# Kernel optimization log

Hardware: AMD Instinct MI355X
Metric: run time of the kernel (lower is better)

## Reference

```python
import math
import jax
import jax.numpy as jnp
from jax import lax

D_MODEL = 2048
BATCH = 1
SEQ = 8192
DEPTH = 2

GRID_W = 64
CTX_LEN = 256
HEAD_DIM = 128
ROPE_THETA = 10000.0
EPS = 1e-6
NEG_INF = -1e30
Q_BLOCK = 128
N_MOD = 6

A_HEADS = D_MODEL // (2 * HEAD_DIM)
A_SUB = HEAD_DIM // 2
B_HEADS = D_MODEL // (2 * HEAD_DIM)
B_KV_HEADS = B_HEADS // 4
C_HEADS = D_MODEL // (2 * HEAD_DIM)
C_KV_HEADS = C_HEADS // 4
C_WINDOW = 128
C_BAND_SIDE = -(-C_WINDOW // Q_BLOCK)
D_HEADS = D_MODEL // (2 * HEAD_DIM)
NA_KH = 8
NA_KW = 16
D_FF = 5632
CONV_W = 3
N_EVEN = (DEPTH + 1) // 2
N_ODD = DEPTH // 2

EVEN_SIZES = (A_HEADS * 2 * A_SUB, A_HEADS * 2 * A_SUB, A_HEADS * HEAD_DIM,
              B_HEADS * HEAD_DIM, B_KV_HEADS * HEAD_DIM, B_KV_HEADS * HEAD_DIM)
ODD_SIZES = (C_HEADS * HEAD_DIM, C_KV_HEADS * HEAD_DIM, C_KV_HEADS * HEAD_DIM,
             D_HEADS * HEAD_DIM, D_HEADS * HEAD_DIM, D_HEADS * HEAD_DIM)
IN_WIDTH = sum(EVEN_SIZES)
MIX_WIDTH = (A_HEADS + B_HEADS) * HEAD_DIM


def rms_norm(x, g):
    xf = x.astype(jnp.float32)
    y = xf * lax.rsqrt(jnp.mean(xf * xf, axis=-1, keepdims=True) + EPS)
    return (y * g.astype(jnp.float32)).astype(x.dtype)


def modulate(h, shift, scale):
    return h * (1 + scale) + shift


def split_cols(t, sizes):
    parts, off = [], 0
    for s in sizes:
        parts.append(t[..., off:off + s])
        off += s
    return parts


def rope_1d(x, pos):
    half = x.shape[-1] // 2
    freqs = ROPE_THETA ** (-jnp.arange(half, dtype=jnp.float32) / half)
    ang = pos.astype(jnp.float32)[:, None] * freqs[None, :]
    cos = jnp.cos(ang)[:, None, :]
    sin = jnp.sin(ang)[:, None, :]
    xf = x.astype(jnp.float32)
    x1, x2 = xf[..., :half], xf[..., half:]
    return jnp.concatenate([x1 * cos - x2 * sin, x2 * cos + x1 * sin], axis=-1).astype(x.dtype)


def rope_2d(x, rows, cols):
    h = x.shape[-1] // 2
    return jnp.concatenate([rope_1d(x[..., :h], rows), rope_1d(x[..., h:], cols)], axis=-1)


def sweep_query_blocks(fn, q):
    b, s = q.shape[:2]
    nb = s // Q_BLOCK
    qb = jnp.moveaxis(q.reshape((b, nb, Q_BLOCK) + q.shape[2:]), 1, 0)
    o = jnp.moveaxis(lax.map(fn, qb), 0, 1)
    return o.reshape((b, s) + o.shape[3:])


def gqa_attend(q, k, v):
    b, s, hq, d = q.shape
    hkv = k.shape[2]
    qg = q.reshape(b, s, hkv, hq // hkv, d)
    sc = jnp.einsum('bqhgd,bkhd->bhgqk', qg, k).astype(jnp.float32) * (d ** -0.5)
    p = jax.nn.softmax(sc, axis=-1).astype(v.dtype)
    o = jnp.einsum('bhgqk,bkhd->bqhgd', p, v)
    return o.reshape(b, s, hq, v.shape[-1])


def diff_attend(q, k, v, lam):
    sc = jnp.einsum('bqhmd,bkhmd->bhmqk', q, k).astype(jnp.float32) * (q.shape[-1] ** -0.5)
    p = jax.nn.softmax(sc, axis=-1)
    pd = (p[:, :, 0] - lam * p[:, :, 1]).astype(v.dtype)
    return jnp.einsum('bhqk,bkhd->bqhd', pd, v)


def sink_softmax(sc, sink_hg):
    col = jnp.broadcast_to(sink_hg.astype(jnp.float32)[:, :, None, None], sc.shape[:-1] + (1,))
    p = jax.nn.softmax(jnp.concatenate([sc, col], axis=-1), axis=-1)
    return p[..., :-1]


def ctx_sink_attend(q, k, v, sink):
    b, s, hq, d = q.shape
    hkv = k.shape[2]
    g = hq // hkv
    qg = q.reshape(b, s, hkv, g, d)
    sc = jnp.einsum('bqhgd,bkhd->bhgqk', qg, k).astype(jnp.float32) * (d ** -0.5)
    p = sink_softmax(sc, sink.reshape(hkv, g)).astype(v.dtype)
    return jnp.einsum('bhgqk,bkhd->bqhgd', p, v).reshape(b, s, hq, d)


def window_sink_attend(q, k, v, k_ctx, v_ctx, sink):
    b, s, hq, d = q.shape
    hkv = k.shape[2]
    g = hq // hkv
    t = k_ctx.shape[1]
    nb = s // Q_BLOCK
    pad = C_BAND_SIDE * Q_BLOCK
    n_band = 2 * C_BAND_SIDE + 1
    band_len = n_band * Q_BLOCK

    def band(z):
        zp = jnp.pad(z, ((0, 0), (pad, pad), (0, 0), (0, 0)))
        zb = zp.reshape(b, nb + 2 * C_BAND_SIDE, Q_BLOCK, hkv, z.shape[-1])
        return jnp.concatenate([zb[:, j:j + nb] for j in range(n_band)], axis=2)

    kb, vb = band(k), band(v)
    qb = q.reshape(b, nb, Q_BLOCK, hkv, g, d)
    blk = jnp.arange(nb)[:, None, None]
    qpos = blk * Q_BLOCK + jnp.arange(Q_BLOCK)[None, :, None]
    kpos = blk * Q_BLOCK - pad + jnp.arange(band_len)[None, None, :]
    valid = (jnp.abs(qpos - kpos) <= C_WINDOW) & (kpos >= 0) & (kpos < s)
    scale = d ** -0.5
    s_lat = jnp.einsum('bnqhgd,bnkhd->bnhgqk', qb, kb).astype(jnp.float32) * scale
    s_lat = jnp.where(valid[None, :, None, None], s_lat, NEG_INF)
    s_ctx = jnp.einsum('bnqhgd,bkhd->bnhgqk', qb, k_ctx).astype(jnp.float32) * scale
    p = sink_softmax(jnp.concatenate([s_ctx, s_lat], axis=-1), sink.reshape(hkv, g)).astype(v.dtype)
    o = (jnp.einsum('bnhgqk,bkhd->bnqhgd', p[..., :t], v_ctx)
         + jnp.einsum('bnhgqk,bnkhd->bnqhgd', p[..., t:], vb))
    return o.reshape(b, s, hq, d)


def neighbourhood_attend(q, k, v, k_ctx, v_ctx, rpb):
    b, s, h, d = q.shape
    t = k_ctx.shape[1]
    n_rows = s // GRID_W
    kh = min(NA_KH, n_rows)
    qg = q.reshape(b, n_rows, GRID_W, h, d)
    kg = k.reshape(b, n_rows, GRID_W, h, d)
    vg = v.reshape(b, n_rows, GRID_W, h, d)
    r = jnp.arange(n_rows)
    r_start = jnp.clip(r - kh // 2, 0, n_rows - kh)
    row_idx = r_start[:, None] + jnp.arange(kh)[None, :]
    k_rows = kg[:, row_idx]
    v_rows = vg[:, row_idx]
    cq = jnp.arange(GRID_W)
    c_start = jnp.clip(cq - NA_KW // 2, 0, GRID_W - NA_KW)
    col_in = (cq[None, :] >= c_start[:, None]) & (cq[None, :] < c_start[:, None] + NA_KW)
    r_off = row_idx - r[:, None] + (NA_KH - 1)
    c_off = jnp.clip(cq[None, :] - cq[:, None], -(NA_KW - 1), NA_KW - 1) + (NA_KW - 1)
    bias = rpb.astype(jnp.float32)[:, r_off[:, None, :, None], c_off[None, :, None, :]]
    scale = d ** -0.5
    s_win = jnp.einsum('brwhd,brikhd->bhrwik', qg, k_rows).astype(jnp.float32) * scale + bias[None]
    s_win = jnp.where(col_in[None, None, None, :, None, :], s_win, NEG_INF)
    s_win = s_win.reshape(b, h, n_rows, GRID_W, kh * GRID_W)
    s_ctx = jnp.einsum('brwhd,bkhd->bhrwk', qg, k_ctx).astype(jnp.float32) * scale
    p = jax.nn.softmax(jnp.concatenate([s_ctx, s_win], axis=-1), axis=-1).astype(v.dtype)
    p_win = p[..., t:].reshape(b, h, n_rows, GRID_W, kh, GRID_W)
    o = (jnp.einsum('bhrwk,bkhd->brwhd', p[..., :t], v_ctx)
         + jnp.einsum('bhrwik,brikhd->brwhd', p_win, v_rows))
    return o.reshape(b, s, h, d)


def even_layer_mixers(p, pc, rows, cols, qk_a, lam_params, subln_g, qk_b, lam_init, need_ctx):
    b, s, _ = p.shape
    t = pc.shape[1]
    aq, ak, av, bq, bk, bv = split_cols(p, EVEN_SIZES)
    caq, cak, cav, cbq, cbk, cbv = split_cols(pc, EVEN_SIZES)
    lam = (jnp.exp(jnp.sum(lam_params[0] * lam_params[1]).astype(jnp.float32))
           - jnp.exp(jnp.sum(lam_params[2] * lam_params[3]).astype(jnp.float32)) + lam_init)
    aq_l = rope_2d(rms_norm(aq.reshape(b, s, 2 * A_HEADS, A_SUB), qk_a[0]), rows, cols).reshape(b, s, A_HEADS, 2, A_SUB)
    ak_l = rope_2d(rms_norm(ak.reshape(b, s, 2 * A_HEADS, A_SUB), qk_a[1]), rows, cols).reshape(b, s, A_HEADS, 2, A_SUB)
    ak_c = rms_norm(cak.reshape(b, t, A_HEADS, 2, A_SUB), qk_a[1])
    av_c = cav.reshape(b, t, A_HEADS, HEAD_DIM)
    ka_all = jnp.concatenate([ak_c, ak_l], axis=1)
    va_all = jnp.concatenate([av_c, av.reshape(b, s, A_HEADS, HEAD_DIM)], axis=1)
    ya = sweep_query_blocks(lambda qb: diff_attend(qb, ka_all, va_all, lam), aq_l)
    ya = rms_norm(ya, subln_g) * (1.0 - lam_init)
    bq_l = rope_2d(rms_norm(bq.reshape(b, s, B_HEADS, HEAD_DIM), qk_b[0]), rows, cols)
    bk_l = rope_2d(rms_norm(bk.reshape(b, s, B_KV_HEADS, HEAD_DIM), qk_b[1]), rows, cols)
    bk_c = rms_norm(cbk.reshape(b, t, B_KV_HEADS, HEAD_DIM), qk_b[1])
    bv_c = cbv.reshape(b, t, B_KV_HEADS, HEAD_DIM)
    kb_all = jnp.concatenate([bk_c, bk_l], axis=1)
    vb_all = jnp.concatenate([bv_c, bv.reshape(b, s, B_KV_HEADS, HEAD_DIM)], axis=1)
    yb = sweep_query_blocks(lambda qb: gqa_attend(qb, kb_all, vb_all), bq_l)
    y = jnp.concatenate([ya.reshape(b, s, -1), yb.reshape(b, s, -1)], axis=-1)
    yc = None
    if need_ctx:
        aq_c = rms_norm(caq.reshape(b, t, A_HEADS, 2, A_SUB), qk_a[0])
        ya_c = rms_norm(diff_attend(aq_c, ak_c, av_c, lam), subln_g) * (1.0 - lam_init)
        bq_c = rms_norm(cbq.reshape(b, t, B_HEADS, HEAD_DIM), qk_b[0])
        yb_c = gqa_attend(bq_c, bk_c, bv_c)
        yc = jnp.concatenate([ya_c.reshape(b, t, -1), yb_c.reshape(b, t, -1)], axis=-1)
    return y, yc


def odd_layer_mixers(p, pc, rows, cols, qk_c, sink, qk_d, rpb, need_ctx):
    b, s, _ = p.shape
    t = pc.shape[1]
    cq, ck, cv, dq, dk, dv = split_cols(p, ODD_SIZES)
    ccq, cck, ccv, cdq, cdk, cdv = split_cols(pc, ODD_SIZES)
    cq_l = rope_2d(rms_norm(cq.reshape(b, s, C_HEADS, HEAD_DIM), qk_c[0]), rows, cols)
    ck_l = rope_2d(rms_norm(ck.reshape(b, s, C_KV_HEADS, HEAD_DIM), qk_c[1]), rows, cols)
    ck_c = rms_norm(cck.reshape(b, t, C_KV_HEADS, HEAD_DIM), qk_c[1])
    cv_c = ccv.reshape(b, t, C_KV_HEADS, HEAD_DIM)
    yc_lat = window_sink_attend(cq_l, ck_l, cv.reshape(b, s, C_KV_HEADS, HEAD_DIM), ck_c, cv_c, sink)
    dq_l = rms_norm(dq.reshape(b, s, D_HEADS, HEAD_DIM), qk_d[0])
    dk_l = rms_norm(dk.reshape(b, s, D_HEADS, HEAD_DIM), qk_d[1])
    dk_c = rms_norm(cdk.reshape(b, t, D_HEADS, HEAD_DIM), qk_d[1])
    dv_c = cdv.reshape(b, t, D_HEADS, HEAD_DIM)
    yd_lat = neighbourhood_attend(dq_l, dk_l, dv.reshape(b, s, D_HEADS, HEAD_DIM), dk_c, dv_c, rpb)
    y = jnp.concatenate([yc_lat.reshape(b, s, -1), yd_lat.reshape(b, s, -1)], axis=-1)
    yc = None
    if need_ctx:
        cq_c = rms_norm(ccq.reshape(b, t, C_HEADS, HEAD_DIM), qk_c[0])
        yc_c = ctx_sink_attend(cq_c, ck_c, cv_c, sink)
        dq_c = rms_norm(cdq.reshape(b, t, D_HEADS, HEAD_DIM), qk_d[0])
        yd_c = gqa_attend(dq_c, dk_c, dv_c)
        yc = jnp.concatenate([yc_c.reshape(b, t, -1), yd_c.reshape(b, t, -1)], axis=-1)
    return y, yc


def depthwise_conv(u, w, bias):
    s = u.shape[1]
    pad = CONV_W // 2
    up = jnp.pad(u, ((0, 0), (pad, pad), (0, 0)))
    out = bias + up[:, 0:s] * w[0]
# ... rest of the reference not shown
```

## Files before the change

kernel.hip:

```cpp
#include <hip/hip_runtime.h>
#include <hip/hip_cooperative_groups.h>
#include <hip/hip_bf16.h>
#include <cstdio>
#include <cstdint>
#include <cmath>
namespace cg = cooperative_groups;
namespace pg8 {
#define PG8_LAS __attribute__((address_space(3)))
typedef unsigned short bf16_t;
typedef short bf16x8 __attribute__((ext_vector_type(8)));
typedef float f32x4 __attribute__((ext_vector_type(4)));
typedef unsigned u32x4 __attribute__((ext_vector_type(4)));
constexpr int BM = 256, BK = 64, HALF = 128, HTB = HALF * BK * 2  , STAGE_BYTES = 8 * HTB, NXCD = 8, WGM = 4;

__host__ __device__ __forceinline__ int lds_byte(int r, int c) { const int st = (r >> 4) * 2 + (c >> 5), rr = r & 15, cc = c & 31, ob = rr * 64 + cc * 2; return st * 1024 + (ob ^ (((ob >> 9) & 1) << 5)); }
__host__ __device__ __forceinline__ void stage_rc(int b, int& R, int& C) { const int st = b / 1024, sb = b % 1024, swz = sb ^ (((sb >> 9) & 1) << 5); R = (st >> 1) * 16 + swz / 64; C = (st & 1) * 32 + (swz % 64) / 2; }
__host__ __device__ __forceinline__ int perm32(int rho) { const int n = rho >> 4, i = rho & 15; return 8 * (i >> 2) + 4 * n + (i & 3); }

struct Unit { int pm, pn, k0; };
struct Gemm { const bf16_t* A; const bf16_t* Bt; int M, N, K, ld; };

struct StaticOrder {
    int nM, nN, nwg, G, c;
    __host__ __device__ void init(int M, int N, int G_, int c_) { nM = M / BM; nN = N / BM; nwg = nM * nN; G = G_; c = c_; }
    __host__ __device__ bool next(int i, Unit& u) const {
        const long L = (long)i * G + c; if (L >= nwg) return false;
        int wgid = (int)L; { const int q = nwg / NXCD, r = nwg % NXCD, xcd = wgid % NXCD, off = wgid / NXCD; wgid = (xcd < r ? xcd * (q + 1) : r * (q + 1) + (xcd - r) * q) + off; }
        const int nig = WGM * nN, gid = wgid / nig, fm = gid * WGM, gsz = (nM - fm) < WGM ? (nM - fm) : WGM;
        u.pm = fm + ((wgid % nig) % gsz); u.pn = (wgid % nig) / gsz; u.k0 = 0; return true;
    }
    __device__ __forceinline__ void a_ready(const Unit&) const {}
    __device__ __forceinline__ void done(const Unit&) const {}
};

__device__ __forceinline__ unsigned cvt_pk_bf16(float lo, float hi) { unsigned r; asm volatile("v_cvt_pk_bf16_f32 %0, %1, %2" : "=v"(r) : "v"(lo), "v"(hi)); return r; }
typedef float f32x2 __attribute__((ext_vector_type(2)));
__device__ __forceinline__ f32x2 gelu_pk(f32x2 v) {
    const f32x2 av = __builtin_elementwise_abs(v), d = av * 0.2316418882f + 1.0f;
    f32x2 t; t.x = __builtin_amdgcn_rcpf(d.x); t.y = __builtin_amdgcn_rcpf(d.y);
    f32x2 q = t * 0.5307027145f + (-0.7265760135f); q = q * t + 0.7107068705f; q = q * t + (-0.142248368f); q = q * t + 0.127414796f; q = q * t;
    const f32x2 s = (v * v) * (-0.72134752044f);
    f32x2 e; e.x = __builtin_amdgcn_exp2f(s.x); e.y = __builtin_amdgcn_exp2f(s.y);
    const f32x2 m = v * (q * e), r = v - m;
    f32x2 o; o.x = v.x < 0.f ? m.x : r.x; o.y = v.y < 0.f ? m.y : r.y; return o;
}

template <int ACT  > struct EpiBf16 {
    static constexpr bool PERM = true, AFTER_DRAIN = false; static_assert(ACT == 0 || ACT == 1, "EpiBf16: ACT is 0 (none) or 1 (gelu_pk)");
    bf16_t* O; int ldc; const float* bias; int split_cols; size_t split_stride; float scale0;
    __device__ __forceinline__ void operator()(const f32x4 (&acc)[2][2][4][2], const Unit& u, int wr, int wc, int fr, int fq) const {
        const int row0 = u.pm * BM + wr * 64 + fr; int colt = u.pn * BM; bf16_t* base = O;
        float sc = 1.f; if (split_cols) { const int t = colt / split_cols; base += (size_t)t * split_stride; colt -= t * split_cols; if (t == 0) sc = scale0; }
        const int col0 = colt + wc * 32 + 8 * fq, bcol0 = u.pn * BM + wc * 32 + 8 * fq;
        f32x4 bv[2][2];
#pragma unroll
        for (int bj = 0; bj < 2; ++bj)
#pragma unroll
            for (int n = 0; n < 2; ++n) bv[bj][n] = bias ? *(const f32x4*)(bias + bcol0 + bj * HALF + 4 * n) : (f32x4){0.f, 0.f, 0.f, 0.f};
#pragma unroll
        for (int ai = 0; ai < 2; ++ai)
#pragma unroll
            for (int m = 0; m < 4; ++m) { bf16_t* rowp = base + (size_t)(row0 + ai * HALF + m * 16) * ldc + col0;
#pragma unroll
                for (int bj = 0; bj < 2; ++bj) { f32x4 v0 = acc[ai][bj][m][0] + bv[bj][0], v1 = acc[ai][bj][m][1] + bv[bj][1];
                    if (ACT == 1) { f32x2 a = gelu_pk((f32x2){v0[0], v0[1]}), b = gelu_pk((f32x2){v0[2], v0[3]}), c = gelu_pk((f32x2){v1[0], v1[1]}), d = gelu_pk((f32x2){v1[2], v1[3]});
                        v0 = (f32x4){a.x, a.y, b.x, b.y}; v1 = (f32x4){c.x, c.y, d.x, d.y}; }
                    v0 = v0 * sc; v1 = v1 * sc; u32x4 w; w.x = cvt_pk_bf16(v0[0], v0[1]); w.y = cvt_pk_bf16(v0[2], v0[3]); w.z = cvt_pk_bf16(v1[0], v1[1]); w.w = cvt_pk_bf16(v1[2], v1[3]);
                    *(u32x4*)(rowp + bj * HALF) = w; } }
    }
};
typedef unsigned u32x2_t __attribute__((ext_vector_type(2)));
struct EpiGateRes {
    static constexpr bool PERM = false, AFTER_DRAIN = false;
    const float* base_ctx; const float* base_lat; float* out; const float* gate_ctx; const float* gate_lat; int row_off;
    __device__ __forceinline__ void operator()(const f32x4 (&acc)[2][2][4][2], const Unit& u, int wr, int wc, int fr, int fq) const {
        const int grow0 = row_off + u.pm * BM; const bool isctx = grow0 < 256;
        const float* base = isctx ? base_ctx : base_lat; const float* gate = isctx ? gate_ctx : gate_lat;
        const int col0 = u.pn * BM + wc * 32 + 4 * fq;
        f32x4 gv[2][2];
#pragma unroll
        for (int bj = 0; bj < 2; ++bj)
#pragma unroll
            for (int n = 0; n < 2; ++n) gv[bj][n] = *(const f32x4*)(gate + col0 + bj * HALF + n * 16);
#pragma unroll
        for (int ai = 0; ai < 2; ++ai)
#pragma unroll
            for (int m = 0; m < 4; ++m) { const size_t off = (size_t)(grow0 + ai * HALF + wr * 64 + m * 16 + fr) * 2048 + col0;
#pragma unroll
                for (int bj = 0; bj < 2; ++bj)
#pragma unroll
                    for (int n = 0; n < 2; ++n) { const f32x4 b = *(const f32x4*)(base + off + bj * HALF + n * 16);
                        *(f32x4*)(out + off + bj * HALF + n * 16) = b + gv[bj][n] * acc[ai][bj][m][n]; }
                if (m & 1) asm volatile("" ::: "memory"); }
    }
};
struct SplitKOrder {
    int nN, nsub, ksub, G, c;
    __device__ bool next(int i, Unit& u) const { const int L = i * G + c; if (L >= nsub) return false; u.pm = 0; u.pn = L % nN; u.k0 = (L / nN) * ksub; return true; }
    __device__ __forceinline__ void a_ready(const Unit&) const {}
    __device__ __forceinline__ void done(const Unit&) const {}
};
struct EpiGateAtomic {
    static constexpr bool PERM = false, AFTER_DRAIN = false;
    float* out; const float* gate;
    __device__ __forceinline__ void operator()(const f32x4 (&acc)[2][2][4][2], const Unit& u, int wr, int wc, int fr, int fq) const {
        const int col0 = u.pn * BM + wc * 32 + 4 * fq;
#pragma unroll
        for (int bj = 0; bj < 2; ++bj)
#pragma unroll
            for (int n = 0; n < 2; ++n) { const f32x4 gv = *(const f32x4*)(gate + col0 + bj * HALF + n * 16);
#pragma unroll
                for (int ai = 0; ai < 2; ++ai)
#pragma unroll
                    for (int m = 0; m < 4; ++m) { float* o = out + (size_t)(ai * HALF + wr * 64 + m * 16 + fr) * 2048 + col0 + bj * HALF + n * 16; const f32x4 v = gv * acc[ai][bj][m][n];
                        __hip_atomic_fetch_add(o + 0, v.x, __ATOMIC_RELAXED, __HIP_MEMORY_SCOPE_AGENT); __hip_atomic_fetch_add(o + 1, v.y, __ATOMIC_RELAXED, __HIP_MEMORY_SCOPE_AGENT);
                        __hip_atomic_fetch_add(o + 2, v.z, __ATOMIC_RELAXED, __HIP_MEMORY_SCOPE_AGENT); __hip_atomic_fetch_add(o + 3, v.w, __ATOMIC_RELAXED, __HIP_MEMORY_SCOPE_AGENT); } }
    }
};
struct EpiConvGate {
    static constexpr bool PERM = true, AFTER_DRAIN = false;
    bf16_t* A2; bf16_t* U; const float* cw; const float* cb; int row_off;
    __device__ __forceinline__ void operator()(const f32x4 (&acc)[2][2][4][2], const Unit& u, int wr, int wc, int fr, int fq) const {
        const int lane = fq * 16 + fr;
        const int src_prev = fr > 0 ? lane - 1 : lane + 15, src_next = fr < 15 ? lane + 1 : lane - 15;
        const int ch0 = u.pn * 128 + wc * 32 + 8 * fq;
        const size_t urow0 = (size_t)row_off + (size_t)u.pm * BM + wr * 64 + fr;
#pragma unroll
        for (int n = 0; n < 2; ++n) {
            const int ch = ch0 + 4 * n;
            const f32x4 wa0 = *(const f32x4*)(cw + ch), wa1 = *(const f32x4*)(cw + 11264 + ch), wa2 = *(const f32x4*)(cw + 2 * 11264 + ch), ba = *(const f32x4*)(cb + ch);
            const f32x4 wg0 = *(const f32x4*)(cw + 5632 + ch), wg1 = *(const f32x4*)(cw + 11264 + 5632 + ch), wg2 = *(const f32x4*)(cw + 2 * 11264 + 5632 + ch), bg = *(const f32x4*)(cb + 5632 + ch);
#pragma unroll
            for (int ai = 0; ai < 2; ++ai)
#pragma unroll
                for (int m = 0; m < 4; ++m) {
                    const f32x4 ca = acc[ai][0][m][n], cg = acc[ai][1][m][n];
                    const f32x4 pa_src = (m > 0 && fr == 15) ? acc[ai][0][m > 0 ? m - 1 : 0][n] : ca, pg_src = (m > 0 && fr == 15) ? acc[ai][1][m > 0 ? m - 1 : 0][n] : cg;
                    const f32x4 na_src = (m < 3 && fr == 0) ? acc[ai][0][m < 3 ? m + 1 : 3][n] : ca, ng_src = (m < 3 && fr == 0) ? acc[ai][1][m < 3 ? m + 1 : 3][n] : cg;
                    f32x4 pa, pg, na, ng;
#pragma unroll
                    for (int e = 0; e < 4; ++e) { pa[e] = __shfl(pa_src[e], src_prev); pg[e] = __shfl(pg_src[e], src_prev); na[e] = __shfl(na_src[e], src_next); ng[e] = __shfl(ng_src[e], src_next); }
                    const size_t ur = urow0 + ai * HALF + m * 16;
                    const bool deferred = (m == 0 && fr == 0) || (m == 3 && fr == 15);
                    const bool raw = (m == 0 && fr <= 1) || (m == 3 && fr >= 14);
                    if (raw) { u32x2_t w; w.x = cvt_pk_bf16(ca[0], ca[1]); w.y = cvt_pk_bf16(ca[2], ca[3]); *(u32x2_t*)(U + ur * 11264 + ch) = w;
                               w.x = cvt_pk_bf16(cg[0], cg[1]); w.y = cvt_pk_bf16(cg[2], cg[3]); *(u32x2_t*)(U + ur * 11264 + 5632 + ch) = w; }
                    if (!deferred) {
                        const f32x4 oa = ba + pa * wa0 + ca * wa1 + na * wa2, og = bg + pg * wg0 + cg * wg1 + ng * wg2;
                        f32x4 y;
#pragma unroll
                        for (int e = 0; e < 4; ++e) y[e] = og[e] * __builtin_amdgcn_rcpf(1.f + __expf(-og[e])) * oa[e];
                        u32x2_t w; w.x = cvt_pk_bf16(y[0], y[1]); w.y = cvt_pk_bf16(y[2], y[3]);
                        *(u32x2_t*)(A2 + ur * 5632 + ch) = w;
                    }
                }
        }
    }
};
template <int LAYER> struct EpiQKV {
    static constexpr bool PERM = true, AFTER_DRAIN = false;
    bf16_t* P; const float* gtab; PG8_LAS float* part;
    __device__ __forceinline__ void operator()(const f32x4 (&acc)[2][2][4][2], const Unit& u, int wr, int wc, int fr, int fq) const {
        const int pn = u.pn;
        bool plain, w64, rope; const float* g;
        if (LAYER == 0) { plain = (pn >= 8 && pn < 12) || pn == 17; w64 = pn < 8; rope = true; g = gtab + (pn < 4 ? 0 : 64) + (pn < 8 ? 0 : 64) + (pn < 16 ? 0 : 128); }
        else            { plain = pn == 5 || pn >= 14; w64 = false; rope = pn < 5; g = gtab + (pn < 4 ? 0 : 128) + (pn < 5 ? 0 : 128) + (pn < 10 ? 0 : 128); }
// ... 126 lines not shown
            const char* a3 = a2 + kstep; const char* b3 = b2 + kstep;
            if (last && has_next) S.a_ready(nxt);
            if constexpr (SP2) {
            PG8_LDB(B0, 0, 0); PG8_LDB(B1, 0, 1); PG8_SCHED; PG8_LDA(At, 0, 0); PG8_STAGE(PG8_SA(1, 1), a1 + hstep, voffA);
            PG8_WAIT_V(8); PG8_WAIT_L(0); PG8_BAR; PG8_MMA(0, 0, At, B0); PG8_MMA(0, 1, At, B1); PG8_BAR; PG8_SCHED;
            PG8_LDA(At, 0, 1); PG8_STAGE(PG8_SB(0, 0), b2, voffB); PG8_STAGE(PG8_SB(0, 1), b2 + hstep, voffB); PG8_STAGE(PG8_SA(0, 0), a2, voffA);
            PG8_WAIT_V(8); PG8_WAIT_L(0); PG8_BAR; PG8_MMA(1, 0, At, B0); PG8_MMA(1, 1, At, B1); PG8_BAR; PG8_SCHED;
            PG8_LDB(B0, 1, 0); PG8_LDB(B1, 1, 1); PG8_SCHED; PG8_LDA(At, 1, 0); PG8_STAGE(PG8_SA(0, 1), a2 + hstep, voffA);
            PG8_WAIT_V(8); PG8_WAIT_L(0); PG8_BAR; PG8_MMA(0, 0, At, B0); PG8_MMA(0, 1, At, B1); PG8_BAR; PG8_SCHED;
            PG8_LDA(At, 1, 1); PG8_STAGE(PG8_SB(1, 0), b3, voffB); PG8_STAGE(PG8_SB(1, 1), b3 + hstep, voffB); PG8_STAGE(PG8_SA(1, 0), a3, voffA);
            PG8_WAIT_V(8); PG8_WAIT_L(0); PG8_BAR; PG8_MMA(1, 0, At, B0); PG8_MMA(1, 1, At, B1); PG8_BAR; PG8_SCHED;
            } else {
            PG8_LDB(B0, 0, 0); PG8_SCHED; PG8_LDA(At, 0, 0); PG8_STAGE(PG8_SA(1, 1), a1 + hstep, voffA);
            PG8_WAIT_L(8); PG8_BAR; PG8_WAIT_L(0); PG8_MMA(0, 0, At, B0); PG8_BAR; PG8_SCHED;
            PG8_LDB(B1, 0, 1); PG8_STAGE(PG8_SB(0, 0), b2, voffB);
            PG8_BAR; PG8_WAIT_L(0); PG8_MMA(0, 1, At, B1); PG8_BAR;
            PG8_LDA(At, 0, 1); PG8_STAGE(PG8_SA(0, 0), a2, voffA);
            PG8_BAR; PG8_WAIT_L(0); PG8_MMA(1, 0, At, B0); PG8_BAR; PG8_SCHED;
            PG8_STAGE(PG8_SB(0, 1), b2 + hstep, voffB);
            PG8_WAIT_V(6); PG8_BAR; PG8_MMA(1, 1, At, B1); PG8_BAR;
            PG8_LDB(B0, 1, 0); PG8_SCHED; PG8_LDA(At, 1, 0); PG8_STAGE(PG8_SA(0, 1), a2 + hstep, voffA);
            PG8_WAIT_L(8); PG8_BAR; PG8_WAIT_L(0); PG8_MMA(0, 0, At, B0); PG8_BAR; PG8_SCHED;
            PG8_LDB(B1, 1, 1); PG8_STAGE(PG8_SB(1, 0), b3, voffB);
            PG8_BAR; PG8_WAIT_L(0); PG8_MMA(0, 1, At, B1); PG8_BAR;
            PG8_LDA(At, 1, 1); PG8_STAGE(PG8_SA(1, 0), a3, voffA);
            PG8_BAR; PG8_WAIT_L(0); PG8_MMA(1, 0, At, B0); PG8_BAR; PG8_SCHED;
            PG8_STAGE(PG8_SB(1, 1), b3 + hstep, voffB);
            PG8_WAIT_V(6); PG8_BAR; PG8_MMA(1, 1, At, B1); PG8_BAR;
            }
        }
        if constexpr (ALIGN_EPI) { if (wr == 0) PG8_BAR; }
        if constexpr (!Epi::AFTER_DRAIN) { E(acc, cur, wr, wc, fr, fq); S.done(cur); }
        if (!has_next) break;
#pragma unroll
        for (int a = 0; a < 2; ++a)
#pragma unroll
            for (int b = 0; b < 2; ++b)
#pragma unroll
                for (int m = 0; m < 4; ++m)
#pragma unroll
                    for (int n = 0; n < 2; ++n) acc[a][b][m][n] = (f32x4){0.f, 0.f, 0.f, 0.f};
        cur = nxt; cA = nA; cB = nB; ++ui;
        if constexpr (ALIGN_EPI) { if (wr == 1) PG8_BAR; }
    }
    PG8_WAIT_V(0);
    if constexpr (!ALIGN_EPI) { if (wr == 0) PG8_BAR; }
    PG8_BAR;
    if constexpr (Epi::AFTER_DRAIN) { E.fused(acc, cur, wr, wc, fr, fq, lds, wid, lane); S.done(cur); }
#undef PG8_SA
#undef PG8_SB
#undef PG8_STAGE
#undef PG8_LDA
#undef PG8_LDB
#undef PG8_MMA
#undef PG8_WAIT_V
#undef PG8_WAIT_L
#undef PG8_BAR
#undef PG8_SCHED
}
}
namespace att {
using bf16 = __hip_bfloat16;
using bf16x8 = __attribute__((ext_vector_type(8))) short;
using s16x4  = __attribute__((ext_vector_type(4))) short;
using f32x16 = __attribute__((ext_vector_type(16))) float;
using u32x4  = __attribute__((ext_vector_type(4))) unsigned;
constexpr int LDP = 4608;
constexpr int LDY = 2048;
constexpr int SHM_V = 64 * 128 * 2, SHM_K = 64 * 128 * 2;
constexpr int NSLOT = 3;
constexpr int OFF_Q = 2 * SHM_V + 2 * SHM_K;
constexpr int OFF_WS = 131072, OFF_TAB = OFF_WS + 8 * 64 * 4, ATT_LDS = OFF_TAB + 2048;
constexpr float THR = 8.f;


#define SBAR() __builtin_amdgcn_sched_barrier(0)
__device__ __forceinline__ int crow(int r, int hi) { return (r & 3) + 8 * (r >> 2) + 4 * hi; }
__device__ __forceinline__ unsigned cvtpk(float lo, float hi) { unsigned r; asm volatile("v_cvt_pk_bf16_f32 %0, %1, %2" : "=v"(r) : "v"(lo), "v"(hi)); return r; }
__device__ __forceinline__ bf16x8 ld8(const bf16* p) { return *reinterpret_cast<const bf16x8*>(p); }
template <int DQK> __device__ __forceinline__ int kswz(int row, int colB) {
  if constexpr (DQK == 128) return row * 256 + (colB ^ ((((row & 7) | (((row >> 4) & 1) << 3))) << 4));
  else return row * 128 + (colB ^ (((((row >> 1) & 3) | (((row >> 4) & 1) << 2))) << 4));
}

template <int DQK> __device__ __forceinline__ void partialSM(f32x16& p0, f32x16& p1, float& m_reg, float& mn, float& alpha) {
  constexpr float SCALE = (DQK == 128) ? 0.088388347648318440f : 0.125f;
  constexpr float C = SCALE * 1.4426950408889634f;
  float pmax = p0[0];
#pragma unroll
  for (int r = 1; r < 16; ++r) pmax = fmaxf(pmax, p0[r]);
#pragma unroll
  for (int r = 0; r < 16; ++r) pmax = fmaxf(pmax, p1[r]);
  { auto rr = __builtin_amdgcn_permlane32_swap(__float_as_uint(pmax), __float_as_uint(pmax), false, false);
    pmax = fmaxf(__uint_as_float(rr[0]), __uint_as_float(rr[1])); }
  if (__builtin_expect(__all(pmax - m_reg <= THR / SCALE), 1)) { mn = m_reg; alpha = 1.f; }
  else { mn = fmaxf(m_reg, pmax); alpha = __builtin_amdgcn_exp2f((m_reg - mn) * C); m_reg = mn; }
  float mnC = -mn * C;
#pragma unroll
  for (int r = 0; r < 16; ++r) p0[r] = fmaf(p0[r], C, mnC);
#pragma unroll
  for (int r = 0; r < 16; ++r) p1[r] = fmaf(p1[r], C, mnC);
#pragma unroll
  for (int r = 0; r < 16; ++r) p0[r] = __builtin_amdgcn_exp2f(p0[r]);
}
__device__ __forceinline__ void finishSM(f32x16& p0, f32x16& p1, float alpha, float& l_reg, bf16x8& pa0, bf16x8& pa1, bf16x8& pa2, bf16x8& pa3) {
#pragma unroll
  for (int r = 0; r < 16; ++r) p1[r] = __builtin_amdgcn_exp2f(p1[r]);
  float ps = 0;
#pragma unroll
  for (int r = 0; r < 16; ++r) ps += p0[r];
#pragma unroll
  for (int r = 0; r < 16; ++r) ps += p1[r];
  { auto rr = __builtin_amdgcn_permlane32_swap(__float_as_uint(ps), __float_as_uint(ps), false, false);
    ps = __uint_as_float(rr[0]) + __uint_as_float(rr[1]); }
  l_reg = l_reg * alpha + ps;
#define PK4(P, BASE, OUT) do { unsigned a0 = cvtpk(P[BASE + 0], P[BASE + 1]), a1 = cvtpk(P[BASE + 2], P[BASE + 3]);   \
    unsigned b0 = cvtpk(P[BASE + 4], P[BASE + 5]), b1 = cvtpk(P[BASE + 6], P[BASE + 7]);                              \
    auto r0 = __builtin_amdgcn_permlane32_swap(a0, b0, false, false); auto r1 = __builtin_amdgcn_permlane32_swap(a1, b1, false, false); \
    u32x4 w = {r0[0], r1[0], r0[1], r1[1]}; OUT = *reinterpret_cast<bf16x8*>(&w); } while (0)
  PK4(p0, 0, pa0); PK4(p0, 8, pa1); PK4(p1, 0, pa2); PK4(p1, 8, pa3);
#undef PK4
}
template <int DQK, bool QREG> __device__ __forceinline__ void qkt(f32x16& p0, f32x16& p1, const bf16* Ks, const bf16x8* qr, const char* Qimg, int r32, int hi) {
  p0 = f32x16{}; p1 = f32x16{};
#pragma unroll
  for (int d0 = 0; d0 < DQK / 16; ++d0) { int cb = (d0 * 16 + hi * 8) * 2;
    bf16x8 q; if constexpr (QREG) q = qr[d0]; else q = *reinterpret_cast<const bf16x8*>(Qimg + d0 * 1024);
    bf16x8 b0 = *reinterpret_cast<const bf16x8*>((const char*)Ks + kswz<DQK>(r32, cb));
    bf16x8 b1 = *reinterpret_cast<const bf16x8*>((const char*)Ks + kswz<DQK>(32 + r32, cb));
    p0 = __builtin_amdgcn_mfma_f32_32x32x16_bf16(b0, q, p0, 0, 0, 0);
    p1 = __builtin_amdgcn_mfma_f32_32x32x16_bf16(b1, q, p1, 0, 0, 0); }
}
__device__ __forceinline__ int v_st(int k, int c) { const int kk = (k & ~0xC) | ((k & 4) << 1) | ((k & 8) >> 1); return ((kk >> 3) * 4 + (c >> 5)) * 512 + ((kk & 7) * 32 + (c & 31)) * 2; }
__device__ __forceinline__ int v_rd_base(int lane) { return ((lane & 3) << 3) | (((lane >> 2) & 3) << 6) | (((lane >> 4) & 1) << 5) | (((lane >> 5) & 1) << 8); }
constexpr int v_rd_off(int d0, int ks, int half) { return d0 * 512 + ks * 4096 + half * 2048; }
template <int OFF> __device__ __forceinline__ s16x4 tr_read(int vb) {
  s16x4 r; asm volatile("ds_read_b64_tr_b16 %0, %1 offset:%2" : "=&v"(r) : "v"(vb), "i"(OFF) : "memory"); return r;
}
template <int D0> __device__ __forceinline__ void pv_one(f32x16& od, int vb, bf16x8 pa0, bf16x8 pa1, bf16x8 pa2, bf16x8 pa3) {
  const s16x4 l0 = tr_read<v_rd_off(D0, 0, 0)>(vb), h0 = tr_read<v_rd_off(D0, 0, 1)>(vb), l1 = tr_read<v_rd_off(D0, 1, 0)>(vb), h1 = tr_read<v_rd_off(D0, 1, 1)>(vb);
  const s16x4 l2 = tr_read<v_rd_off(D0, 2, 0)>(vb), h2 = tr_read<v_rd_off(D0, 2, 1)>(vb), l3 = tr_read<v_rd_off(D0, 3, 0)>(vb), h3 = tr_read<v_rd_off(D0, 3, 1)>(vb);
  asm volatile("s_waitcnt lgkmcnt(0)" ::: "memory"); SBAR();
#define PK(L, H) (bf16x8){L[0], L[1], L[2], L[3], H[0], H[1], H[2], H[3]}
  od = __builtin_amdgcn_mfma_f32_32x32x16_bf16(pa0, PK(l0, h0), od, 0, 0, 0);
  od = __builtin_amdgcn_mfma_f32_32x32x16_bf16(pa1, PK(l1, h1), od, 0, 0, 0);
  od = __builtin_amdgcn_mfma_f32_32x32x16_bf16(pa2, PK(l2, h2), od, 0, 0, 0);
  od = __builtin_amdgcn_mfma_f32_32x32x16_bf16(pa3, PK(l3, h3), od, 0, 0, 0);
#undef PK
}
__device__ __forceinline__ void pv_d0(f32x16* o, int vb, bf16x8 pa0, bf16x8 pa1, bf16x8 pa2, bf16x8 pa3) {
  pv_one<0>(o[0], vb, pa0, pa1, pa2, pa3); pv_one<1>(o[1], vb, pa0, pa1, pa2, pa3); pv_one<2>(o[2], vb, pa0, pa1, pa2, pa3); pv_one<3>(o[3], vb, pa0, pa1, pa2, pa3);
}

struct MaskCtx { int a, b, c; const float* tab; };
template <int MODE> __device__ __forceinline__ void apply_mask(f32x16& p0, f32x16& p1, int j, const MaskCtx& mc, int hi) {
  if constexpr (MODE == 0) return;
  if (j < 4) return;
  if constexpr (MODE == 1) {
    const int kt0 = mc.b + (j - 4) * 64;
#pragma unroll
    for (int r = 0; r < 16; ++r) {
      const int k0 = kt0 + crow(r, hi), k1 = k0 + 32;
      const int d0 = mc.a - k0, d1 = mc.a - k1;
      const bool v0 = (d0 <= 128) && (d0 >= -128) && (k0 >= 0) && (k0 < 8192);
      const bool v1 = (d1 <= 128) && (d1 >= -128) && (k1 >= 0) && (k1 < 8192);
      p0[r] = v0 ? p0[r] : -1e30f; p1[r] = v1 ? p1[r] : -1e30f;
    }
  } else if constexpr (MODE == 2) {
    const int kr = mc.c + (j - 4);
    const int rs = min(max(mc.a - 4, 0), 120);
    const bool rv = (kr >= rs) && (kr < rs + 8);
    const int cs = min(max(mc.b - 8, 0), 48);
    const int tb = (rv ? (kr - mc.a + 7) : 7) * 31 - mc.b + 15;
#pragma unroll
    for (int r = 0; r < 16; ++r) {
      const int c0 = crow(r, hi), c1 = c0 + 32;
      const bool v0 = rv && (c0 >= cs) && (c0 < cs + 16);
      const bool v1 = rv && (c1 >= cs) && (c1 < cs + 16);
      const float b0 = mc.tab[v0 ? tb + c0 : 0], b1 = mc.tab[v1 ? tb + c1 : 0];
      p0[r] = v0 ? p0[r] + b0 : -1e30f; p1[r] = v1 ? p1[r] + b1 : -1e30f;
    }
  }
}

template <int DQK, int MODE>
__device__ __forceinline__ void pv_partial(f32x16* o, int vb, bf16x8 pa0, bf16x8 pa1, bf16x8 pa2, bf16x8 pa3, f32x16& p0, f32x16& p1, float& m_reg, float& mn, float& alpha, int j, const MaskCtx& mc, int hi) {
  constexpr float SCALE = (DQK == 128) ? 0.088388347648318440f : 0.125f;
  constexpr float C = SCALE * 1.4426950408889634f;
  apply_mask<MODE>(p0, p1, j, mc, hi);
  pv_one<0>(o[0], vb, pa0, pa1, pa2, pa3);
  float pm0 = p0[0];
#pragma unroll
  for (int r = 1; r < 16; ++r) pm0 = fmaxf(pm0, p0[r]);
  SBAR();
  pv_one<1>(o[1], vb, pa0, pa1, pa2, pa3);
  float pmax = pm0;
#pragma unroll
  for (int r = 0; r < 16; ++r) pmax = fmaxf(pmax, p1[r]);
  { auto rr = __builtin_amdgcn_permlane32_swap(__float_as_uint(pmax), __float_as_uint(pmax), false, false);
    pmax = fmaxf(__uint_as_float(rr[0]), __uint_as_float(rr[1])); }
  if (__builtin_expect(__all(pmax - m_reg <= THR / SCALE), 1)) { mn = m_reg; alpha = 1.f; }
  else { mn = fmaxf(m_reg, pmax); alpha = __builtin_amdgcn_exp2f((m_reg - mn) * C); m_reg = mn; }
  const float mnC = -mn * C;
  SBAR();
  pv_one<2>(o[2], vb, pa0, pa1, pa2, pa3);
#pragma unroll
  for (int r = 0; r < 16; ++r) p0[r] = fmaf(p0[r], C, mnC);
#pragma unroll
  for (int r = 0; r < 16; ++r) p1[r] = fmaf(p1[r], C, mnC);
  SBAR();
  pv_one<3>(o[3], vb, pa0, pa1, pa2, pa3);
#pragma unroll
  for (int r = 0; r < 16; ++r) p0[r] = __builtin_amdgcn_exp2f(p0[r]);
}

template <int DQK, int MODE>
__device__ __forceinline__ void attn_core(const bf16* __restrict__ Qb, const bf16* __restrict__ Kh, const bf16* __restrict__ Vh, const int NT, const int band0,
                                          const MaskCtx& mc, char* lds, f32x16 (&o)[4], float& m_reg, float& l_reg) {
  int tid_ = threadIdx.x; asm volatile("" : "+v"(tid_));
  const int tid = tid_, wid = tid >> 6, lane = tid & 63, r32 = lane & 31, hi = lane >> 5;
  constexpr int NSL = (MODE == 0) ? NSLOT : 2;
  bf16* V_lds = (bf16*)lds; bf16* K_lds = (bf16*)(lds + NSL * SHM_V);
  float* ws = (float*)(lds + OFF_WS) + wid * 64; float* al_l = ws + 32;
  m_reg = -1e30f; l_reg = 0.f;
#pragma unroll
  for (int d = 0; d < 4; ++d) o[d] = f32x16{};
  constexpr bool QREG = (MODE == 0);
  constexpr int SDEPTH = (MODE == 0) ? 2 : 1;
  bf16x8 qr[DQK / 16];
  const bf16* Qw = Qb + (long)(wid * 32 + r32) * LDP + hi * 8;
#pragma unroll
  for (int d0 = 0; d0 < DQK / 16; ++d0) qr[d0] = ld8(Qw + d0 * 16);
  char* Qimg = lds + OFF_Q + wid * 8192 + lane * 16;
  const int sr = tid >> 4, sc = (tid & 15) * 8, vst0 = v_st(sr, sc), vst1 = v_st(32 + sr, sc);
  const int kr64 = tid >> 3, kc64 = (tid & 7) * 8;
  const int vb0 = (int)(uintptr_t)V_lds + v_rd_base(lane);
  struct { bf16x8 vs0, vs1, ks0, ks1; } sr_[SDEPTH];
#define TROW(j) ((MODE == 0 || (j) < 4) ? (j) * 64 : band0 + ((j) - 4) * 64)
  const unsigned offv0 = (unsigned)(sr * LDP + sc), offv1 = (unsigned)((32 + sr) * LDP + sc), offk64 = (unsigned)(kr64 * LDP + kc64);
#define SLOAD(i, j) do { const long k0_ = (long)TROW(j) * LDP; const bf16* vt_ = Vh + k0_; const bf16* kt_ = Kh + k0_; \
    sr_[i].vs0 = ld8(vt_ + offv0); sr_[i].vs1 = ld8(vt_ + offv1); \
    if constexpr (DQK == 128) { sr_[i].ks0 = ld8(kt_ + offv0); sr_[i].ks1 = ld8(kt_ + offv1); } \
    else { sr_[i].ks0 = ld8(kt_ + offk64); } } while (0)
#define SWRITE(so, i) do { *(bf16x8*)((char*)V_lds + (so) + vst0) = sr_[i].vs0; *(bf16x8*)((char*)V_lds + (so) + vst1) = sr_[i].vs1; \
    if constexpr (DQK == 128) { *(bf16x8*)((char*)K_lds + (so) + kswz<128>(sr, sc * 2)) = sr_[i].ks0; *(bf16x8*)((char*)K_lds + (so) + kswz<128>(32 + sr, sc * 2)) = sr_[i].ks1; } \
    else { *(bf16x8*)((char*)K_lds + (so) + kswz<64>(kr64, kc64 * 2)) = sr_[i].ks0; } } while (0)
#define SWAIT() do { if constexpr (SDEPTH == 2) asm volatile("s_waitcnt vmcnt(4)" ::: "memory"); else asm volatile("s_waitcnt vmcnt(0)" ::: "memory"); } while (0)
#define RESC(a) do { if (__any((a) < 1.f)) { if (hi == 0) al_l[r32] = (a); asm volatile("s_waitcnt lgkmcnt(0)" ::: "memory"); \
    _Pragma("unroll") for (int d = 0; d < 4; ++d) _Pragma("unroll") for (int r = 0; r < 16; ++r) o[d][r] *= al_l[crow(r, hi)]; } } while (0)
  f32x16 pA0, pA1, pB0, pB1; float mnA, mnB, alA, alB; bf16x8 pa0, pa1, pa2, pa3;
  constexpr int SE = 0, SO = SDEPTH - 1;
  int s_prev = 0, s_cur = SHM_V, s_next = (NSL == 3) ? 2 * SHM_V : 0;
#define ROT() do { const int t_ = s_prev; s_prev = s_cur; s_cur = s_next; s_next = (NSL == 3) ? t_ : s_prev; } while (0)
  __syncthreads();
  if constexpr (!QREG) {
#pragma unroll
    for (int d0 = 0; d0 < DQK / 16; ++d0) *reinterpret_cast<bf16x8*>(Qimg + d0 * 1024) = qr[d0];
    asm volatile("s_waitcnt lgkmcnt(0)" ::: "memory");
  }
  SLOAD(SE, 0); asm volatile("s_waitcnt vmcnt(0)" ::: "memory"); SWRITE(0, SE); __syncthreads();
  qkt<DQK, QREG>(pA0, pA1, K_lds, qr, Qimg, r32, hi); apply_mask<MODE>(pA0, pA1, 0, mc, hi); partialSM<DQK>(pA0, pA1, m_reg, mnA, alA);
  SLOAD(SO, 1); if constexpr (SDEPTH == 2) { if (2 < NT) SLOAD(SE, 2); }
  SWAIT(); SWRITE(SHM_V, SO); __syncthreads();
  for (int j = 1; j + 1 < NT; j += 2) {
    SBAR(); qkt<DQK, QREG>(pB0, pB1, (bf16*)((char*)K_lds + s_cur), qr, Qimg, r32, hi);
    finishSM(pA0, pA1, alA, l_reg, pa0, pa1, pa2, pa3); SBAR();
    SLOAD(SO, j + SDEPTH); SBAR();
    pv_partial<DQK, MODE>(o, vb0 + s_prev, pa0, pa1, pa2, pa3, pB0, pB1, m_reg, mnB, alB, j, mc, hi);
    if constexpr (NSL == 2) __syncthreads();
    SWAIT(); SWRITE(s_next, SE);
    RESC(alB); __syncthreads(); ROT();
    SBAR(); qkt<DQK, QREG>(pA0, pA1, (bf16*)((char*)K_lds + s_cur), qr, Qimg, r32, hi);
    finishSM(pB0, pB1, alB, l_reg, pa0, pa1, pa2, pa3); SBAR();
    if (SDEPTH == 1 || j + 3 < NT) SLOAD(SE, j + 1 + SDEPTH); SBAR();
    pv_partial<DQK, MODE>(o, vb0 + s_prev, pa0, pa1, pa2, pa3, pA0, pA1, m_reg, mnA, alA, j + 1, mc, hi);
    if constexpr (NSL == 2) __syncthreads();
    SWAIT(); SWRITE(s_next, SO);
    RESC(alA); __syncthreads(); ROT();
  }
  SBAR(); qkt<DQK, QREG>(pB0, pB1, (bf16*)((char*)K_lds + s_cur), qr, Qimg, r32, hi);
  finishSM(pA0, pA1, alA, l_reg, pa0, pa1, pa2, pa3); SBAR();
  pv_partial<DQK, MODE>(o, vb0 + s_prev, pa0, pa1, pa2, pa3, pB0, pB1, m_reg, mnB, alB, NT - 1, mc, hi);
  RESC(alB);
  finishSM(pB0, pB1, alB, l_reg, pa0, pa1, pa2, pa3); SBAR();
  pv_d0(o, vb0 + s_cur, pa0, pa1, pa2, pa3);
  asm volatile("s_waitcnt vmcnt(0)" ::: "memory");
#undef ROT
#undef TROW
#undef SLOAD
#undef SWRITE
#undef SWAIT
#undef RESC
}

__device__ __forceinline__ void row_recips(float l, float* li_l, int r32, int hi, float (&rli)[16]) {
  if (hi == 0) li_l[r32] = l;
  asm volatile("s_waitcnt lgkmcnt(0)" ::: "memory");
#pragma unroll
  for (int r = 0; r < 16; ++r) rli[r] = __builtin_amdgcn_rcpf(li_l[crow(r, hi)]);
  asm volatile("s_waitcnt lgkmcnt(0)" ::: "memory");
}
__device__ __forceinline__ unsigned short f2bf16(float f) { unsigned u = __builtin_bit_cast(unsigned, f); return (unsigned short)((u + 0x7fffu + ((u >> 16) & 1u)) >> 16); }
#undef SBAR
}
#define LAS __attribute__((address_space(3)))
typedef unsigned short bf16_t;
typedef unsigned v4u __attribute__((ext_vector_type(4)));
typedef unsigned v2u __attribute__((ext_vector_type(2)));
typedef float f32x4 __attribute__((ext_vector_type(4)));
constexpr int NWAVES = 8, NTHR = 512;
constexpr int DM = 2048, SEQ = 8192, CTX = 256, MTOT = SEQ + CTX, INW = 4608, DFF = 5632, UPW = 2 * DFF, NMODC = 6 * DM;
constexpr float EPS = 1e-6f;
constexpr size_t MiB = 1u << 20;
constexpr size_t WS_MOD = 0;
constexpr size_t MOD_BYTES = (size_t)2 * 2 * NMODC * 4;
constexpr size_t WS_BAR = 256 * 1024, CTL_ZERO_BYTES = 512 * 1024;
constexpr size_t WS_GTAB = 384 * 1024;
constexpr int MISC_OFF = 145408;
constexpr size_t WS_WIN = 1 * MiB, WS_WOUT = WS_WIN + 36 * MiB, WS_WUP = WS_WOUT + 16 * MiB, WS_WDN = WS_WUP + 88 * MiB;
constexpr size_t WS_H = WS_WDN + 44 * MiB, WS_XR = WS_H + 33 * MiB, WS_A2 = WS_XR + 66 * MiB, WS_U = WS_A2 + 91 * MiB, WS_END = WS_U + 182 * MiB;
constexpr size_t WS_P = WS_U, WS_Y = WS_U + 76 * MiB, WS_O1 = WS_U + 109 * MiB;
static_assert((size_t)(MTOT + 128) * INW * 2 <= 76 * MiB && (size_t)MTOT * DM * 2 <= 33 * MiB && WS_O1 + 256 * 262144 <= WS_END, "overlay map");
static_assert((size_t)MTOT * UPW * 2 <= 182 * MiB && (size_t)MTOT * DFF * 2 <= 91 * MiB && (size_t)MTOT * DM * 4 <= 66 * MiB, "ws map");
constexpr int LDS_BYTES = 147456;

struct Params {
    const float *x, *c, *ctx, *c_ctx, *w_ada, *b_ada, *norm1_g, *w_in, *w_out, *a_qk_g, *a_lambda, *a_subln_g, *b_qk_g, *c_qk_g, *c_sink, *d_qk_g, *d_rpb, *norm2_g, *w_up, *conv_w, *conv_b, *w_down;
    float* out; unsigned char* ws;
};

#define LDS_WAIT() asm volatile("s_waitcnt lgkmcnt(0)" ::: "memory")
__device__ __forceinline__ unsigned f2bf(float f) { unsigned u = __builtin_bit_cast(unsigned, f); return (u + 0x7fffu + ((u >> 16) & 1u)) >> 16; }
__device__ __forceinline__ unsigned pk2(float lo, float hi) { return f2bf(lo) | (f2bf(hi) << 16); }
__device__ __forceinline__ float bf_lo(unsigned w) { return __builtin_bit_cast(float, w << 16); }
__device__ __forceinline__ float bf_hi(unsigned w) { return __builtin_bit_cast(float, w & 0xffff0000u); }
__device__ __forceinline__ float wave_sum(float v) {
#pragma unroll
    for (int o = 1; o < 64; o <<= 1) v += __shfl_xor(v, o);
    return v;
}
__device__ __forceinline__ float silu_f(float v) { return v / (1.f + __expf(-v)); }

__device__ __forceinline__ void transpose_item(const float* __restrict__ W, int K, int N, bf16_t* __restrict__ WT, LAS float* scr, int item, int lane, bool remap_up = false, bool swap_mid = false) {
    const int nblk = N / 64, kb = item / nblk, nb = item % nblk, k0 = 64 * kb, n0 = 64 * nb;
    f32x4 v[16];
#pragma unroll
    for (int i = 0; i < 16; ++i) v[i] = *(const f32x4*)(W + (size_t)(k0 + 4 * i + (lane >> 4)) * N + n0 + (lane & 15) * 4);
#pragma unroll
    for (int i = 0; i < 16; ++i) { LAS float* s = scr + (4 * i + (lane >> 4)) * 65 + (lane & 15) * 4; s[0] = v[i].x; s[1] = v[i].y; s[2] = v[i].z; s[3] = v[i].w; }
    LDS_WAIT();
    const int c = lane & 7;
    const int d0 = !remap_up ? n0 : (n0 < DFF ? 256 * (n0 / 128) + (n0 % 128) : 256 * ((n0 - DFF) / 128) + 128 + ((n0 - DFF) % 128));
#pragma unroll
    for (int j = 0; j < 8; ++j) { const int n = (lane >> 3) + 8 * j; const LAS float* s = scr + (8 * c) * 65 + n;
        v4u o; o.x = pk2(s[0], s[65]); o.y = pk2(s[130], s[195]); o.z = pk2(s[260], s[325]); o.w = pk2(s[390], s[455]);
        const int nd = swap_mid ? ((((n >> 4) == 1) ? 32 : ((n >> 4) == 2) ? 16 : (n & 48)) + (n & 15)) : n;
        *(v4u*)(WT + (size_t)(d0 + nd) * K + k0 + 8 * c) = o; }
    LDS_WAIT();
}

#define PHASE_IDS() int tid_ = threadIdx.x; asm volatile("" : "+v"(tid_)); const int tid = tid_, lane = tid & 63, wave = __builtin_amdgcn_readfirstlane(tid >> 6); \
    const int gw = blockIdx.x * NWAVES + wave, NGW = gridDim.x * NWAVES; (void)lane; (void)gw; (void)NGW
__device__ __forceinline__ void adaln_gemv(const Params& p, int lo, int hi, int first_wg) {
    PHASE_IDS();
    if ((int)blockIdx.x < first_wg) return;
    const int wg = ((int)blockIdx.x - first_wg) * NWAVES + wave, nwg = ((int)gridDim.x - first_wg) * NWAVES;
    float* mod = (float*)(p.ws + WS_MOD);
    for (int it = lo + wg; it < hi; it += nwg) {
        const int i = it / 3072, r = it % 3072, kc = r / 48, cgp = r % 48, col = cgp * 256 + lane * 4;
        const float* W = p.w_ada + (size_t)i * DM * NMODC + (size_t)(kc * 32) * NMODC + col;
        f32x4 a0 = {0.f, 0.f, 0.f, 0.f}, a1 = {0.f, 0.f, 0.f, 0.f};
#pragma unroll 8
        for (int k = 0; k < 32; ++k) { const f32x4 w = *(const f32x4*)(W + (size_t)k * NMODC);
            const float s0 = silu_f(p.c[kc * 32 + k]), s1 = silu_f(p.c_ctx[kc * 32 + k]); a0 += w * s0; a1 += w * s1; }
        if (kc == 0) { const f32x4 b = *(const f32x4*)(p.b_ada + (size_t)i * NMODC + col); a0 += b; a1 += b; }
        float* m0 = mod + (size_t)(i * 2 + 0) * NMODC + col; float* m1 = mod + (size_t)(i * 2 + 1) * NMODC + col;
        atomicAdd(m0 + 0, a0.x); atomicAdd(m0 + 1, a0.y); atomicAdd(m0 + 2, a0.z); atomicAdd(m0 + 3, a0.w);
        atomicAdd(m1 + 0, a1.x); atomicAdd(m1 + 1, a1.y); atomicAdd(m1 + 2, a1.z); atomicAdd(m1 + 3, a1.w);
    }
}
__device__ __forceinline__ void prologue_phase(const Params& p, LAS unsigned char* lds) {
    PHASE_IDS();
    if (blockIdx.x == 0) { float* gt = (float*)(p.ws + WS_GTAB);
        for (int q = tid; q < 896; q += NTHR) gt[q] = q < 128 ? p.a_qk_g[q] : q < 384 ? p.b_qk_g[q - 128] : q < 640 ? p.c_qk_g[q - 384] : p.d_qk_g[q - 640]; }
}

constexpr int I_IN = (DM / 64) * (INW / 64), I_OUT = (DM / 64) * (DM / 64), I_UP = (DM / 64) * (UPW / 64), I_DN = (DFF / 64) * (DM / 64), I_L = I_IN + I_OUT + I_UP + I_DN;
__device__ __forceinline__ void convert_items(const Params& p, LAS unsigned char* lds, int lo, int hi, int first_wg) {
    PHASE_IDS();
    if ((int)blockIdx.x < first_wg) return;
    LAS float* scr = (LAS float*)(lds + wave * 16640);
    bf16_t* Win = (bf16_t*)(p.ws + WS_WIN); bf16_t* Wout = (bf16_t*)(p.ws + WS_WOUT); bf16_t* Wup = (bf16_t*)(p.ws + WS_WUP); bf16_t* Wdn = (bf16_t*)(p.ws + WS_WDN);
    const int wg = ((int)blockIdx.x - first_wg) * NWAVES + wave, nwg = ((int)gridDim.x - first_wg) * NWAVES;
    for (int it = lo + wg; it < hi; it += nwg) {
        const int i = it / I_L; int r = it % I_L;
        if (r < I_IN) { const int n0 = (r % (INW / 64)) * 64;
            const bool sw = (i == 0) ? (n0 >= 3072 && n0 < 4352) : (n0 < 1280);
            transpose_item(p.w_in + (size_t)i * DM * INW, DM, INW, Win + (size_t)i * INW * DM, scr, r, lane, false, sw); continue; } r -= I_IN;
        if (r < I_OUT) { transpose_item(p.w_out + (size_t)i * DM * DM, DM, DM, Wout + (size_t)i * DM * DM, scr, r, lane); continue; } r -= I_OUT;
        if (r < I_UP) { transpose_item(p.w_up + (size_t)i * DM * UPW, DM, UPW, Wup + (size_t)i * UPW * DM, scr, r, lane, true); continue; } r -= I_UP;
        transpose_item(p.w_down + (size_t)i * DFF * DM, DFF, DM, Wdn + (size_t)i * DM * DFF, scr, r, lane);
    }
}
// ... 409 lines not shown
```

Before: 2.815 ms.

## Load K/V tiles via direct global-to-LDS DMA in unmasked attention path

For the unmasked attention mode, K and V tiles are now fetched with global_load_lds_dwordx4 straight into LDS, with precomputed swizzled offsets, and rotated through a triple buffer. This replaces the register-staged load-then-store pipeline and is meant to cut VGPR pressure and LDS write instructions while overlapping the next tile's DMA with the current QK and PV compute. It also raises the GEMM workgroup grouping factor WGM from 4 to 8 to change L2 tile reuse. The risks are that the hand-derived swizzle offsets must match the existing LDS read layouts, and that the loop now waits for all outstanding loads to finish at every step.

```diff
diff --git a/kernel.hip b/kernel.hip
--- a/kernel.hip
+++ b/kernel.hip
@@ -11,7 +11,7 @@
 typedef short bf16x8 __attribute__((ext_vector_type(8)));
 typedef float f32x4 __attribute__((ext_vector_type(4)));
 typedef unsigned u32x4 __attribute__((ext_vector_type(4)));
-constexpr int BM = 256, BK = 64, HALF = 128, HTB = HALF * BK * 2  , STAGE_BYTES = 8 * HTB, NXCD = 8, WGM = 4;
+constexpr int BM = 256, BK = 64, HALF = 128, HTB = HALF * BK * 2  , STAGE_BYTES = 8 * HTB, NXCD = 8, WGM = 8;
 
 __host__ __device__ __forceinline__ int lds_byte(int r, int c) { const int st = (r >> 4) * 2 + (c >> 5), rr = r & 15, cc = c & 31, ob = rr * 64 + cc * 2; return st * 1024 + (ob ^ (((ob >> 9) & 1) << 5)); }
 __host__ __device__ __forceinline__ void stage_rc(int b, int& R, int& C) { const int st = b / 1024, sb = b % 1024, swz = sb ^ (((sb >> 9) & 1) << 5); R = (st >> 1) * 16 + swz / 64; C = (st & 1) * 32 + (swz % 64) / 2; }
@@ -444,6 +444,8 @@
   pv_one<0>(o[0], vb, pa0, pa1, pa2, pa3); pv_one<1>(o[1], vb, pa0, pa1, pa2, pa3); pv_one<2>(o[2], vb, pa0, pa1, pa2, pa3); pv_one<3>(o[3], vb, pa0, pa1, pa2, pa3);
 }
 
+__device__ __forceinline__ void glds16(const void* gsrc, unsigned lds_dst) { unsigned keep;
+  asm volatile("s_mov_b32 %0, m0\n\ts_mov_b32 m0, %2\n\ts_nop 0\n\tglobal_load_lds_dwordx4 %1, off\n\ts_mov_b32 m0, %0" : "=&s"(keep) : "v"(gsrc), "s"(lds_dst) : "memory"); }
 struct MaskCtx { int a, b, c; const float* tab; };
 template <int MODE> __device__ __forceinline__ void apply_mask(f32x16& p0, f32x16& p1, int j, const MaskCtx& mc, int hi) {
   if constexpr (MODE == 0) return;
@@ -541,6 +543,56 @@
 #define RESC(a) do { if (__any((a) < 1.f)) { if (hi == 0) al_l[r32] = (a); asm volatile("s_waitcnt lgkmcnt(0)" ::: "memory"); \
     _Pragma("unroll") for (int d = 0; d < 4; ++d) _Pragma("unroll") for (int r = 0; r < 16; ++r) o[d][r] *= al_l[crow(r, hi)]; } } while (0)
   f32x16 pA0, pA1, pB0, pB1; float mnA, mnB, alA, alB; bf16x8 pa0, pa1, pa2, pa3;
+  if constexpr (MODE == 0) {
+    const int widu = __builtin_amdgcn_readfirstlane(wid);
+    constexpr int NKI = DQK / 64, NVI = 2;
+    unsigned koff[NKI], voff[NVI];
+#pragma unroll
+    for (int i = 0; i < NKI; ++i) { const int p16 = (widu * NKI + i) * 64 + lane;
+      if constexpr (DQK == 128) { const int row = p16 >> 4, slot = p16 & 15, f = (row & 7) | (((row >> 4) & 1) << 3); koff[i] = (unsigned)(row * LDP + ((slot ^ f) << 3)); }
+      else                      { const int row = p16 >> 3, slot = p16 & 7,  f = ((row >> 1) & 3) | (((row >> 4) & 1) << 2); koff[i] = (unsigned)(row * LDP + ((slot ^ f) << 3)); } }
+#pragma unroll
+    for (int i = 0; i < NVI; ++i) { const int off = ((widu * NVI + i) * 64 + lane) * 16, sub = off >> 9, within = (off & 511) >> 1;
+      const int kk = (sub >> 2) * 8 + (within >> 5), k = (kk & ~0xC) | ((kk & 4) << 1) | ((kk & 8) >> 1), c = (sub & 3) * 32 + (within & 31);
+      voff[i] = (unsigned)(k * LDP + c); }
+    const unsigned ldsV = (unsigned)(uintptr_t)V_lds + (unsigned)widu * (NVI * 1024u), ldsK = (unsigned)(uintptr_t)K_lds + (unsigned)widu * (NKI * 1024u);
+#define DMA_TILE(jj, so) do { const long k0_ = (long)(jj) * 64 * LDP; const bf16* vt_ = Vh + k0_; const bf16* kt_ = Kh + k0_; \
+    _Pragma("unroll") for (int i_ = 0; i_ < NKI; ++i_) glds16(kt_ + koff[i_], (unsigned)__builtin_amdgcn_readfirstlane(ldsK + (unsigned)(so) + i_ * 1024u)); \
+    _Pragma("unroll") for (int i_ = 0; i_ < NVI; ++i_) glds16(vt_ + voff[i_], (unsigned)__builtin_amdgcn_readfirstlane(ldsV + (unsigned)(so) + i_ * 1024u)); } while (0)
+#define VMWAIT0() asm volatile("s_waitcnt vmcnt(0)" ::: "memory")
+#define RESCD(a) do { if (__any((a) < 1.f)) { if (hi == 0) al_l[r32] = (a); asm volatile("s_waitcnt lgkmcnt(0)" ::: "memory"); \
+    _Pragma("unroll") for (int d = 0; d < 4; ++d) _Pragma("unroll") for (int r = 0; r < 16; ++r) o[d][r] *= al_l[crow(r, hi)]; } } while (0)
+    int s_prev = 0, s_cur = SHM_V, s_next = 2 * SHM_V;
+    __syncthreads();
+    DMA_TILE(0, 0); VMWAIT0(); __syncthreads();
+    DMA_TILE(1, SHM_V);
+    qkt<DQK, true>(pA0, pA1, K_lds, qr, nullptr, r32, hi); partialSM<DQK>(pA0, pA1, m_reg, mnA, alA);
+    VMWAIT0(); __syncthreads();
+    for (int j = 1; j + 1 < NT; j += 2) {
+      DMA_TILE(j + 1, s_next);
+      SBAR(); qkt<DQK, true>(pB0, pB1, (bf16*)((char*)K_lds + s_cur), qr, nullptr, r32, hi);
+      finishSM(pA0, pA1, alA, l_reg, pa0, pa1, pa2, pa3); SBAR();
+      pv_partial<DQK, 0>(o, vb0 + s_prev, pa0, pa1, pa2, pa3, pB0, pB1, m_reg, mnB, alB, j, mc, hi);
+      RESCD(alB); VMWAIT0(); __syncthreads();
+      { const int t_ = s_prev; s_prev = s_cur; s_cur = s_next; s_next = t_; }
+      if (j + 2 < NT) DMA_TILE(j + 2, s_next);
+      SBAR(); qkt<DQK, true>(pA0, pA1, (bf16*)((char*)K_lds + s_cur), qr, nullptr, r32, hi);
+      finishSM(pB0, pB1, alB, l_reg, pa0, pa1, pa2, pa3); SBAR();
+      pv_partial<DQK, 0>(o, vb0 + s_prev, pa0, pa1, pa2, pa3, pA0, pA1, m_reg, mnA, alA, j + 1, mc, hi);
+      RESCD(alA); VMWAIT0(); __syncthreads();
+      { const int t_ = s_prev; s_prev = s_cur; s_cur = s_next; s_next = t_; }
+    }
+    SBAR(); qkt<DQK, true>(pB0, pB1, (bf16*)((char*)K_lds + s_cur), qr, nullptr, r32, hi);
+    finishSM(pA0, pA1, alA, l_reg, pa0, pa1, pa2, pa3); SBAR();
+    pv_partial<DQK, 0>(o, vb0 + s_prev, pa0, pa1, pa2, pa3, pB0, pB1, m_reg, mnB, alB, NT - 1, mc, hi);
+    RESCD(alB);
+    finishSM(pB0, pB1, alB, l_reg, pa0, pa1, pa2, pa3); SBAR();
+    pv_d0(o, vb0 + s_cur, pa0, pa1, pa2, pa3);
+#undef DMA_TILE
+#undef VMWAIT0
+#undef RESCD
+    return;
+  }
   constexpr int SE = 0, SO = SDEPTH - 1;
   int s_prev = 0, s_cur = SHM_V, s_next = (NSL == 3) ? 2 * SHM_V : 0;
 #define ROT() do { const int t_ = s_prev; s_prev = s_cur; s_cur = s_next; s_next = (NSL == 3) ? t_ : s_prev; } while (0)
```

Result: no change. 2.761 ms (-1.9%).
